# Optimization experiments

Hardware: AMD Instinct MI355X
Metric: run time of the kernel (lower is better)

## Reference

```python
import math
import jax
import jax.numpy as jnp
from jax import lax
import numpy as np


D_MODEL = 1024
BATCH = 4
SEQ = 4096
DEPTH = 2
DEC_BATCH = 2
DEC_SEQ = 16384

GRID_W = 64
PLE_DIM = 256
D_FF = 2816
QBLK = 128
NORM_EPS = 1e-6
ROPE_THETA = 10000.0
NEG_INF = -1e30

HA = 8
Q_RANK = 256
KV_RANK = 128
NOPE_A = 64
ROPE_A = 32
V_A = 64
QK_A = NOPE_A + ROPE_A

HD = 64
DIL_PAIRS = ((128, 1), (512, 4), (2048, 16))
N_GROUPS_B = 3
HPG_B = 4
N_HEADS_B = N_GROUPS_B * HPG_B
T5_BUCKETS = 32
T5_MAX_DIST = 1024

HC = 8
KVC = 2
GC = HC // KVC

N_BRANCH = 3
A_COLS = Q_RANK + KV_RANK + ROPE_A
B_COLS = 3 * N_HEADS_B * HD
C_COLS = (HC + 2 * KVC) * HD
IN_COLS = A_COLS + B_COLS + C_COLS


def rmsnorm(x, g):
    xf = x.astype(jnp.float32)
    y = xf * lax.rsqrt(jnp.mean(xf * xf, axis=-1, keepdims=True) + NORM_EPS)
    return (y * g.astype(jnp.float32)).astype(x.dtype)


def swiglu(x, w_in, w_out):
    a, b = jnp.split(x @ w_in, 2, axis=-1)
    return (jax.nn.silu(a) * b) @ w_out


def rope(x, pos):
    half = x.shape[-1] // 2
    freqs = (ROPE_THETA ** (-np.arange(half) / half)).astype(np.float32)
    ang = pos.astype(jnp.float32)[:, None] * jnp.asarray(freqs)[None, :]
    cos = jnp.cos(ang)[:, None, :].astype(x.dtype)
    sin = jnp.sin(ang)[:, None, :].astype(x.dtype)
    x1, x2 = x[..., :half], x[..., half:]
    return jnp.concatenate([x1 * cos - x2 * sin, x1 * sin + x2 * cos], axis=-1)


def dense_attn(q, k, v, scale):
    B, S, Hk, G, dk = q.shape
    nq = S // QBLK
    qb = q.reshape(B, nq, QBLK, Hk, G, dk).transpose(1, 0, 2, 3, 4, 5)

    def one_block(qi):
        s = jnp.einsum('bqhgd,bkhd->bhgqk', qi, k).astype(jnp.float32) * scale
        p = jax.nn.softmax(s, axis=-1).astype(v.dtype)
        return jnp.einsum('bhgqk,bkhd->bqhgd', p, v)

    o = lax.map(one_block, qb)
    return o.transpose(1, 0, 2, 3, 4, 5).reshape(B, S, Hk, G, v.shape[-1])


def t5_bucket(rel):
    nb = T5_BUCKETS // 2
    max_exact = nb // 2
    n = np.abs(rel)
    large = max_exact + (np.log(np.maximum(n, 1) / max_exact) / math.log(T5_MAX_DIST / max_exact) * (nb - max_exact)).astype(np.int32)
    large = np.minimum(large, nb - 1)
    return (rel > 0).astype(np.int32) * nb + np.where(n < max_exact, n, large).astype(np.int32)


def local_attn(q, k, v, bias, R):
    N, L, H, dh = q.shape
    nb = -(-L // R)
    Lp = nb * R
    qp = jnp.pad(q, ((0, 0), (0, Lp - L), (0, 0), (0, 0))).reshape(N, nb, R, H, dh)
    kpad = ((0, 0), (R, Lp - L + R), (0, 0), (0, 0))
    kb = jnp.pad(k, kpad).reshape(N, nb + 2, R, H, dh)
    vb = jnp.pad(v, kpad).reshape(N, nb + 2, R, H, dh)
    kw = jnp.concatenate([kb[:, :-2], kb[:, 1:-1], kb[:, 2:]], axis=2)
    vw = jnp.concatenate([vb[:, :-2], vb[:, 1:-1], vb[:, 2:]], axis=2)
    qpos = np.arange(Lp).reshape(nb, R)[:, :, None]
    kpos = (np.arange(nb)[:, None] * R - R + np.arange(3 * R)[None, :])[:, None, :]
    valid = (np.abs(kpos - qpos) <= R) & (kpos >= 0) & (kpos < L)
    s = jnp.einsum('nbqhd,nbkhd->nbhqk', qp, kw).astype(jnp.float32) * (dh ** -0.5) + bias
    s = jnp.where(jnp.asarray(valid)[None, :, None], s, NEG_INF)
    lse = jax.nn.logsumexp(s, axis=-1)
    p = jnp.exp(s - lse[..., None]).astype(v.dtype)
    o = jnp.einsum('nbhqk,nbkhd->nbqhd', p, vw).reshape(N, Lp, H, dh)[:, :L]
    lse = lse.transpose(0, 1, 3, 2).reshape(N, Lp, H)[:, :L]
    return o, lse


def dilated_group(q, k, v, tab, window, dil):
    B, S, H, dh = q.shape
    R = window // (2 * dil)
    L = S // dil

    def split(t):
        return t.reshape(B, L, dil, H, dh).transpose(0, 2, 1, 3, 4).reshape(B * dil, L, H, dh)

    qi = np.arange(R)[:, None]
    kj = np.arange(3 * R)[None, :]
    bucket = t5_bucket((kj - R - qi) * dil)
    bias = jnp.transpose(tab[bucket], (2, 0, 1)).astype(jnp.float32)
    o, lse = local_attn(split(q), split(k), split(v), bias, R)
    o = o.reshape(B, dil, L, H, dh).transpose(0, 2, 1, 3, 4).reshape(B, S, H, dh)
    lse = lse.reshape(B, dil, L, H).transpose(0, 2, 1, 3).reshape(B, S, H)
    return o, lse


def mla_mixer(a_in, pos, g_cq, g_ckv, w_uq, w_ukv, g_q, g_k):
    B, S, _ = a_in.shape
    c_q = rmsnorm(a_in[..., :Q_RANK], g_cq)
    c_kv = rmsnorm(a_in[..., Q_RANK:Q_RANK + KV_RANK], g_ckv)
    k_rope = a_in[..., Q_RANK + KV_RANK:][:, :, None, :]
    q = (c_q @ w_uq).reshape(B, S, HA, QK_A)
    kv = (c_kv @ w_ukv).reshape(B, S, HA, NOPE_A + V_A)
    q_nope = rmsnorm(q[..., :NOPE_A], g_q[:NOPE_A])
    q_rope = rope(rmsnorm(q[..., NOPE_A:], g_q[NOPE_A:]), pos)
    k_nope = rmsnorm(kv[..., :NOPE_A], g_k[:NOPE_A])
    k_rope = rope(rmsnorm(k_rope, g_k[NOPE_A:]), pos)
    q = jnp.concatenate([q_nope, q_rope], axis=-1)
    k = jnp.concatenate([k_nope, jnp.broadcast_to(k_rope, (B, S, HA, ROPE_A))], axis=-1)
    v = kv[..., NOPE_A:]
    o = dense_attn(q[:, :, :, None, :], k, v, QK_A ** -0.5)
    return o.reshape(B, S, HA * V_A)


def dilated_mixer(b_in, g_q, g_k, rel_bias):
    B, S, _ = b_in.shape
    qkv = b_in.reshape(B, S, 3, N_GROUPS_B, HPG_B, HD)
    q = rmsnorm(qkv[:, :, 0], g_q)
    k = rmsnorm(qkv[:, :, 1], g_k)
    v = qkv[:, :, 2]
    outs = []
    lses = []
    for g, (window, dil) in enumerate(DIL_PAIRS):
        tab = rel_bias[:, g * HPG_B:(g + 1) * HPG_B]
        o, l = dilated_group(q[:, :, g], k[:, :, g], v[:, :, g], tab, window, dil)
        outs.append(o)
        lses.append(l)
    outs = jnp.stack(outs, axis=0)
    lses = jnp.stack(lses, axis=0)
    alpha = jax.nn.softmax(lses, axis=0).astype(outs.dtype)
    o = jnp.sum(alpha[..., None] * outs, axis=0)
    return o.reshape(B, S, HPG_B * HD)


def axial_rope(t, row_pos, col_pos):
    h = t.shape[-1] // 2
    return jnp.concatenate([rope(t[..., :h], row_pos), rope(t[..., h:], col_pos)], axis=-1)


def axial_gqa_mixer(c_in, row_pos, col_pos, g_q, g_k):
    B, S, _ = c_in.shape
    q = c_in[..., :HC * HD].reshape(B, S, HC, HD)
    k = c_in[..., HC * HD:(HC + KVC) * HD].reshape(B, S, KVC, HD)
    v = c_in[..., (HC + KVC) * HD:].reshape(B, S, KVC, HD)
    q = axial_rope(rmsnorm(q, g_q), row_pos, col_pos)
    k = axial_rope(rmsnorm(k, g_k), row_pos, col_pos)
    o = dense_attn(q.reshape(B, S, KVC, GC, HD), k, v, HD ** -0.5)
    return o.reshape(B, S, HC * HD)


def _layer(x, pe, W, i, pos, row_pos, col_pos):
    B, S, _ = x.shape
    x = x + 0.5 * swiglu(rmsnorm(x, W['g_ffn1'][i]), W['w_ffn1_in'][i], W['w_ffn1_out'][i])
    u = rmsnorm(x, W['g_mix'][i])
    proj = u @ W['w_in'][i]
    a_in = proj[..., :A_COLS]
    b_in = proj[..., A_COLS:A_COLS + B_COLS]
    c_in = proj[..., A_COLS + B_COLS:]
    o_a = mla_mixer(a_in, pos, W['g_cq'][i], W['g_ckv'][i], W['w_uq'][i], W['w_ukv'][i], W['g_qa'][i], W['g_ka'][i])
    o_b = dilated_mixer(b_in, W['g_qb'][i], W['g_kb'][i], W['rel_bias'])
    o_c = axial_gqa_mixer(c_in, row_pos, col_pos, W['g_qc'][i], W['g_kc'][i])
    gates = jax.nn.sigmoid(u @ W['w_gate'][i] + W['b_gate'][i]).reshape(B, S, N_BRANCH, D_MODEL)
    merged = (gates[:, :, 0] * (o_a @ W['w_oa'][i])
              + gates[:, :, 1] * (o_b @ W['w_ob'][i])
              + gates[:, :, 2] * (o_c @ W['w_oc'][i]))
    x = x + merged @ W['w_out'][i]
    x = x + 0.5 * swiglu(rmsnorm(x, W['g_ffn2'][i]), W['w_ffn2_in'][i], W['w_ffn2_out'][i])
    g = jax.nn.sigmoid(rmsnorm(x, W['g_ple'][i]) @ W['w_pg'][i])
    return x + g * (pe @ W['w_ple'][i])


def _trunk(x, p, W):
    S = x.shape[1]
    rows = S // GRID_W
    pos = jnp.arange(S, dtype=jnp.int32)
    row_pos = jnp.repeat(jnp.arange(rows, dtype=jnp.int32), GRID_W)
    col_pos = pos % GRID_W
    for i in range(DEPTH):
        x = _layer(x, p[i], W, i, pos, row_pos, col_pos)
    return x


def setup_inputs(seed: int = 0) -> dict:
    key = jax.random.key(seed)
    keys = jax.random.split(key, 32)
    cnt = [0]

    def nk():
        k = keys[cnt[0]]
        cnt[0] += 1
        return k

    def nrm(shape, fan_in):
        return jax.random.normal(nk(), shape, jnp.float32) * (fan_in ** -0.5)

    def gain(shape):
        return 1.0 + 0.05 * jax.random.normal(nk(), shape, jnp.float32)

    L = DEPTH
    return {
        'x_prompt': jax.random.normal(nk(), (BATCH, SEQ, D_MODEL), jnp.float32),
        'x_sample': jax.random.normal(nk(), (DEC_BATCH, DEC_SEQ, D_MODEL), jnp.float32),
        'p_prompt': jax.random.normal(nk(), (DEPTH, BATCH, SEQ, PLE_DIM), jnp.float32),
        'p_sample': jax.random.normal(nk(), (DEPTH, DEC_BATCH, DEC_SEQ, PLE_DIM), jnp.float32),
        'g_ffn1': gain((L, D_MODEL)),
        'w_ffn1_in': nrm((L, D_MODEL, 2 * D_FF), D_MODEL),
        'w_ffn1_out': nrm((L, D_FF, D_MODEL), D_FF),
        'g_mix': gain((L, D_MODEL)),
        'w_in': nrm((L, D_MODEL, IN_COLS), D_MODEL),
        'g_cq': gain((L, Q_RANK)),
        'g_ckv': gain((L, KV_RANK)),
        'w_uq': nrm((L, Q_RANK, HA * QK_A), Q_RANK),
        'w_ukv': nrm((L, KV_RANK, HA * (NOPE_A + V_A)), KV_RANK),
        'g_qa': gain((L, QK_A)),
        'g_ka': gain((L, QK_A)),
        'g_qb': gain((L, HD)),
        'g_kb': gain((L, HD)),
        'rel_bias': 0.5 * jax.random.normal(nk(), (T5_BUCKETS, N_HEADS_B), jnp.float32),
        'g_qc': gain((L, HD)),
        'g_kc': gain((L, HD)),
        'w_gate': nrm((L, D_MODEL, N_BRANCH * D_MODEL), D_MODEL),
        'b_gate': 0.1 * jax.random.normal(nk(), (L, N_BRANCH * D_MODEL), jnp.float32),
        'w_oa': nrm((L, HA * V_A, D_MODEL), HA * V_A),
        'w_ob': nrm((L, HPG_B * HD, D_MODEL), HPG_B * HD),
        'w_oc': nrm((L, HC * HD, D_MODEL), HC * HD),
        'w_out': nrm((L, D_MODEL, D_MODEL), D_MODEL),
        'g_ffn2': gain((L, D_MODEL)),
        'w_ffn2_in': nrm((L, D_MODEL, 2 * D_FF), D_MODEL),
        'w_ffn2_out': nrm((L, D_FF, D_MODEL), D_FF),
        'g_ple': gain((L, D_MODEL)),
        'w_pg': nrm((L, D_MODEL, D_MODEL), D_MODEL),
        'w_ple': nrm((L, PLE_DIM, D_MODEL), PLE_DIM),
    }


def reference(x_prompt, x_sample, p_prompt, p_sample, g_ffn1, w_ffn1_in, w_ffn1_out, g_mix, w_in,
              g_cq, g_ckv, w_uq, w_ukv, g_qa, g_ka, g_qb, g_kb, rel_bias, g_qc, g_kc,
              w_gate, b_gate, w_oa, w_ob, w_oc, w_out, g_ffn2, w_ffn2_in, w_ffn2_out,
              g_ple, w_pg, w_ple):
    W = dict(g_ffn1=g_ffn1, w_ffn1_in=w_ffn1_in, w_ffn1_out=w_ffn1_out, g_mix=g_mix, w_in=w_in,
             g_cq=g_cq, g_ckv=g_ckv, w_uq=w_uq, w_ukv=w_ukv, g_qa=g_qa, g_ka=g_ka,
             g_qb=g_qb, g_kb=g_kb, rel_bias=rel_bias, g_qc=g_qc, g_kc=g_kc,
# ... rest of the reference not shown
```

## Files before the change

kernel.hip:

```cpp
#ifndef DUP
#define DUP -1
#endif
#include <hip/hip_runtime.h>
#include <hip/hip_cooperative_groups.h>
#include <stdint.h>
#include <cstdio>
namespace cg = cooperative_groups;

typedef unsigned short bf16_t;
typedef short bf16x8 __attribute__((ext_vector_type(8)));
typedef float f32x16 __attribute__((ext_vector_type(16)));
typedef float f32x4 __attribute__((ext_vector_type(4)));
typedef float f32x2 __attribute__((ext_vector_type(2)));
typedef unsigned u32x4 __attribute__((ext_vector_type(4)));
typedef unsigned u32x2 __attribute__((ext_vector_type(2)));
typedef __bf16 bf16x2_t __attribute__((ext_vector_type(2)));
#define DI __device__ __forceinline__
#define MFMA(a, b, c) __builtin_amdgcn_mfma_f32_32x32x16_bf16((a), (b), (c), 0, 0, 0)

constexpr int TC = 16384;
constexpr int DM = 1024;
constexpr int DFF = 2816;
constexpr float EPS = 1e-6f;
constexpr float LOG2E = 1.4426950408889634f;
// ... 86 lines not shown
  const int ntk = K >> 6, ntn = N >> 6, nt = ntk * ntn;
  const int tid = tid_(), c = tid & 63, rq = tid >> 6;
  int b0 = (int)blockIdx.x - (rot % (int)gridDim.x); if (b0 < 0) b0 += gridDim.x;
  for (int t = b0; t < nt; t += gridDim.x) {
    const int tn = t / ntk, tk = t - tn * ntk;
    const int n0 = tn << 6, k0 = tk << 6;
    const int sc = map_col(map, n0 + c);
#pragma unroll 4
    for (int r = 0; r < 16; ++r) {
      const int kk = r * 4 + rq;
      float v = 0.f;
      if (sc >= 0) { v = src[(size_t)(k0 + kk) * ld_src + sc]; if (gain) v *= gain[k0 + kk]; }
      lds[c * 65 + kk] = v;
    }
    __syncthreads();
#pragma unroll 4
    for (int r = 0; r < 16; ++r) {
      const int nn = r * 4 + rq;
      dst[(size_t)(n0 + nn) * (K + PADK) + k0 + c] = f2bf(lds[nn * 65 + c]);
    }
    __syncthreads();
  }
}

template <int NJ> DI void zero_acc(f32x16 (&acc)[2][NJ]) {
#pragma unroll
  for (int i = 0; i < 2; ++i)
#pragma unroll
    for (int j = 0; j < NJ; ++j)
#pragma unroll
      for (int r = 0; r < 16; ++r) acc[i][j][r] = 0.f;
}

template <int NJ> DI void gemm_mainloop(const bf16_t* __restrict__ A, int lda, const bf16_t* __restrict__ Bt, int ldb, int K, f32x16 (&acc)[2][NJ], char* lds) {
  const int tid = tid_(), lane = tid & 63, w = tid >> 6, wm = w >> 1, wn = w & 1;
  const int lr = tid >> 3, lc = tid & 7;
  const char* ap = (const char*)A;
  const char* bp = (const char*)Bt;
  const unsigned aoff = (unsigned)(lr * lda + lc * 8) * 2u, boff = (unsigned)(lr * ldb + lc * 8) * 2u;
  const unsigned astep = (unsigned)(32 * lda) * 2u, bstep = (unsigned)(32 * ldb) * 2u;
  constexpr int NB = 2 * NJ;
  u32x4 ra0[4], rb0[NB], ra1[4], rb1[NB];
  const int wofs = lr * LROW + lc * 16;
  const int a_rd = (wm * 64 + (lane & 31)) * LROW + (lane >> 5) * 16;
  const int b_rd = STAGE_OP + (wn * 32 * NJ + (lane & 31)) * LROW + (lane >> 5) * 16;
#define GL1_(RA, RB, i) { RA[i] = *(const u32x4*)(ap + (aoff + (i) * astep)); if ((i) < NB) RB[(i) < NB ? (i) : 0] = *(const u32x4*)(bp + (boff + (i) * bstep)); }
#define LS1_(RA, RB, ST, i) { char* sn_ = lds + (ST) * STAGE; *(u32x4*)(sn_ + wofs + (i) * 32 * LROW) = RA[i]; \
                              if ((i) < NB) *(u32x4*)(sn_ + STAGE_OP + wofs + (i) * 32 * LROW) = RB[(i) < NB ? (i) : 0]; }
#define RF_(ks) { fa0 = *(const bf16x8*)(st_ + a_rd + (ks) * 32); fa1 = *(const bf16x8*)(st_ + a_rd + 32 * LROW + (ks) * 32); \
      _Pragma("unroll") for (int j = 0; j < NJ; ++j) fb[j] = *(const bf16x8*)(st_ + b_rd + j * 32 * LROW + (ks) * 32); }
#define STEP_(ST, DOL, RAL, RBL, DOS, RAS, RBS) { const char* st_ = lds + (ST) * STAGE; \
    bf16x8 fa0, fa1, fb[NJ]; RF_(0); \
    _Pragma("unroll") for (int ks = 0; ks < 4; ++ks) { \
      if (DOL) GL1_(RAL, RBL, ks); \
      const bf16x8 ca0 = fa0, ca1 = fa1; bf16x8 cb[NJ]; \
      _Pragma("unroll") for (int j = 0; j < NJ; ++j) cb[j] = fb[j]; \
      if (ks < 3) RF_(ks + 1); \
      _Pragma("unroll") for (int j = 0; j < NJ; ++j) { acc[0][j] = MFMA(ca0, cb[j], acc[0][j]); acc[1][j] = MFMA(ca1, cb[j], acc[1][j]); } \
      if (DOS) LS1_(RAS, RBS, 1 - (ST), ks); \
      __builtin_amdgcn_sched_barrier(0); } \
    if (DOL) { ap += 128; bp += 128; } }
#pragma unroll
  for (int i = 0; i < 4; ++i) GL1_(ra0, rb0, i);
  ap += 128; bp += 128;
#pragma unroll
  for (int i = 0; i < 4; ++i) GL1_(ra1, rb1, i);
  ap += 128; bp += 128;
// ... 104 lines not shown
      XB_SPIN(xb_ld(&bar[XB_XGEN(b.x)]) == gen, bar);
      __builtin_amdgcn_fence(__ATOMIC_ACQUIRE, "agent");
      asm volatile("s_waitcnt vmcnt(0)" ::: "memory");
    }
  }
  __syncthreads();
}

struct Ctx {
  const Params* p;
  int chunk, layer;
  int S, sshift;
  float* x;
  const float* xin;
  const float* pe0; size_t pe_ls;
  char* ws;
  char* lds;
};
DI bf16_t* wsb(const Ctx& c, size_t off) { return (bf16_t*)(c.ws + off); }
DI float* ss_site(const Ctx& c, int layer, int site) { return (float*)(c.ws + OFF_SS) + ((size_t)layer * 6 + site) * TC; }
DI const bf16_t* wgt(const Ctx& c, size_t off) { return (const bf16_t*)(c.ws + OFF_W) + (size_t)c.layer * W_LAYER + off; }
DI const float* inl(const Ctx& c, int idx, size_t per_layer) { return c.p->in[idx] + (size_t)c.layer * per_layer; }

DI void phase_ffn_in(const Ctx& c, const bf16_t* A, size_t woff, int site) {
  const bf16_t* Bt = wgt(c, woff);
  bf16_t* act = wsb(c, OFF_ACT);
  const float* ss = ss_site(c, c.layer, site);
  float* cl = (float*)c.lds; float* rr = (float*)(c.lds + OFF_RR);
  const int tid = tid_();
  const int xcd_ = blockIdx.x & 7, slot_ = blockIdx.x >> 3, nslot_ = gridDim.x >> 3;
  for (int j_ = slot_; j_ < 16 * 44; j_ += nslot_) {
    const int mt = xcd_ * 16 + (j_ & 15), nt = j_ >> 4;
    f32x16 acc[2][2]; zero_acc<2>(acc);
    gemm_mainloop<2>(A + (size_t)mt * 128 * LDX, LDX, Bt + (size_t)nt * 128 * LDX, LDX, DM, acc, c.lds);
    acc_to_lds<2>(acc, cl);
    if (tid < 128) rr[tid] = rsqrtf(ss[mt * 128 + tid] * (1.0f / DM) + EPS);
    __syncthreads();
    const int c4 = (tid & 15) * 4, r0 = tid >> 4;
#pragma unroll 2
    for (int it = 0; it < 8; ++it) {
      const int row = r0 + 16 * it;
      const float r = rr[row];
      const f32x4 a = *(const f32x4*)(cl + row * CLD + c4);
      const f32x4 b = *(const f32x4*)(cl + row * CLD + 64 + c4);
      float o[4];
#pragma unroll
      for (int e = 0; e < 4; ++e) { const float av = a[e] * r, bv = b[e] * r; o[e] = av * sigmoidf_(av) * bv; }
      u32x2 pq; pq.x = pk2(o[0], o[1]); pq.y = pk2(o[2], o[3]);
      *(u32x2*)(act + (size_t)(mt * 128 + row) * LDACT + nt * 64 + c4) = pq;
    }
    __syncthreads();
  }
}

#if DUP == 300
DI void phase_ffn_probe(const Ctx& c, const bf16_t* A, size_t woff, int site) {
  const bf16_t* Bt = wgt(c, woff);
  bf16_t* act = (bf16_t*)(c.ws + OFF_ACT + (size_t)110 * 1024 * 1024);
  const float* ss = ss_site(c, c.layer, site);
  float* cl = (float*)c.lds; float* rr = (float*)(c.lds + OFF_RR);
  const int tid = tid_();
  const int xcd_ = blockIdx.x & 7, slot_ = blockIdx.x >> 3, nslot_ = gridDim.x >> 3;
  for (int j_ = slot_; j_ < 16 * 44; j_ += nslot_) {
    const int mt = xcd_ * 16 + (j_ & 15), nt = j_ >> 4;
    f32x16 acc[2][2]; zero_acc<2>(acc);
    gemm_mainloop<2>(A + (size_t)(mt & 1) * 128 * LDX, LDX, Bt + (size_t)(nt & 1) * 128 * LDX, LDX, DM, acc, c.lds);
    acc_to_lds<2>(acc, cl);
    if (tid < 128) rr[tid] = rsqrtf(ss[mt * 128 + tid] * (1.0f / DM) + EPS);
    __syncthreads();
    const int c4 = (tid & 15) * 4, r0 = tid >> 4;
#pragma unroll 2
    for (int it = 0; it < 8; ++it) {
      const int row = r0 + 16 * it;
      const float r = rr[row];
      const f32x4 a = *(const f32x4*)(cl + row * CLD + c4);
      const f32x4 b = *(const f32x4*)(cl + row * CLD + 64 + c4);
      float o[4];
#pragma unroll
      for (int e = 0; e < 4; ++e) { const float av = a[e] * r, bv = b[e] * r; o[e] = av * sigmoidf_(av) * bv; }
      u32x2 pq; pq.x = pk2(o[0], o[1]); pq.y = pk2(o[2], o[3]);
      *(u32x2*)(act + (size_t)(mt * 128 + row) * LDACT + nt * 64 + c4) = pq;
    }
    __syncthreads();
  }
}
#endif

DI void phase_resid_gemm(const Ctx& c, const bf16_t* A, int K, size_t woff, float scale, float* ssn) {
  const bf16_t* Bt = wgt(c, woff);
  bf16_t* xb = wsb(c, OFF_XB);
  float* cl = (float*)c.lds;
  const int xcd_ = blockIdx.x & 7, slot_ = blockIdx.x >> 3, nslot_ = gridDim.x >> 3;
  for (int j_ = slot_; j_ < 16 * 8; j_ += nslot_) {
    const int mt = xcd_ * 16 + (j_ & 15), nt = j_ >> 4;
    f32x16 acc[2][2]; zero_acc<2>(acc);
    gemm_mainloop<2>(A + (size_t)mt * 128 * (K + PADK), K + PADK, Bt + (size_t)nt * 128 * (K + PADK), K + PADK, K, acc, c.lds);
    acc_to_lds<2>(acc, cl);
    __syncthreads();
    resid_epilogue<2>(c.x, xb, ssn, mt, nt, cl, scale);
    __syncthreads();
  }
}

DI void load_slot(const float* cl, int row, int col0, float (&v)[64]) {
#pragma unroll
  for (int q = 0; q < 16; ++q) { const f32x4 t = *(const f32x4*)(cl + row * CLD + col0 + q * 4); v[4 * q] = t[0]; v[4 * q + 1] = t[1]; v[4 * q + 2] = t[2]; v[4 * q + 3] = t[3]; }
}
template <int N> DI void store_bf16(bf16_t* dst, const float* v) {
#pragma unroll
  for (int q = 0; q < N / 8; ++q) { u32x4 p; p.x = pk2(v[8 * q], v[8 * q + 1]); p.y = pk2(v[8 * q + 2], v[8 * q + 3]); p.z = pk2(v[8 * q + 4], v[8 * q + 5]); p.w = pk2(v[8 * q + 6], v[8 * q + 7]); *(u32x4*)(dst + 8 * q) = p; }
}
template <int N> DI void rmsnorm_inplace(float* v, const float* __restrict__ g) {
  float s = 0.f;
#pragma unroll
  for (int i = 0; i < N; ++i) s += v[i] * v[i];
  const float r = rsqrtf(s * (1.0f / N) + EPS);
#pragma unroll
  for (int i = 0; i < N; ++i) v[i] = v[i] * r * g[i];
}
DI void rope32(float* v, const f32x2* __restrict__ tab  ) {
#pragma unroll
  for (int i = 0; i < 16; ++i) { const f32x2 cs = tab[i]; const float x1 = v[i], x2 = v[i + 16]; v[i] = x1 * cs.x - x2 * cs.y; v[i + 16] = x1 * cs.y + x2 * cs.x; }
}
DI void vt_write(const float* cl, const float* rr, int col0, int u, bf16_t* dst_row  , int dsh, int L, int pos0) {
  const int d = u & 63, th = u >> 6;
  float v[64];
#pragma unroll
  for (int i = 0; i < 64; ++i) v[i] = cl[(th * 64 + i) * CLD + col0 + d] * rr[th * 64 + i];
  const int p0 = pos0 + th * 64;
  if (dsh == 0) {
    store_bf16<64>(dst_row + p0, v);
  } else if (dsh == 2) {
#pragma unroll
    for (int rr_ = 0; rr_ < 4; ++rr_) {
      float t[16];
#pragma unroll
      for (int a = 0; a < 16; ++a) t[a] = v[4 * a + rr_];
      store_bf16<16>(dst_row + rr_ * L + (p0 >> 2), t);
    }
  } else {
#pragma unroll
    for (int rr_ = 0; rr_ < 16; ++rr_) {
      u32x2 p; p.x = pk2(v[rr_], v[16 + rr_]); p.y = pk2(v[32 + rr_], v[48 + rr_]);
      *(u32x2*)(dst_row + rr_ * L + (p0 >> 4)) = p;
    }
  }
}

DI void phase_proj(const Ctx& c) {
  const bf16_t* A = wsb(c, OFF_XB);
  const bf16_t* Bt = wgt(c, W_IN);
  const float* ss = ss_site(c, c.layer, 1);
  float* ss_cq = ss_site(c, c.layer, 4);
  float* ss_ckv = ss_site(c, c.layer, 5);
  float* cl = (float*)c.lds; float* rr = (float*)(c.lds + OFF_RR);
  const f32x2* rope = (const f32x2*)(c.ws + OFF_ROPE);
  const int tid0 = tid_();
  const int S = c.S, sshift = c.sshift;
  const int xcd_ = blockIdx.x & 7, slot_ = blockIdx.x >> 3, nslot_ = gridDim.x >> 3;
  for (int j_ = slot_; j_ < 16 * 28; j_ += nslot_) {
    const int mt = xcd_ * 16 + (j_ & 15), nt = j_ >> 4;
    f32x16 acc[2][2]; zero_acc<2>(acc);
    gemm_mainloop<2>(A + (size_t)mt * 128 * LDX, LDX, Bt + (size_t)nt * 128 * LDX, LDX, DM, acc, c.lds);
    acc_to_lds<2>(acc, cl);
    const int tid = tid_(), half = __builtin_amdgcn_readfirstlane(tid >> 7), u = tid & 127;
    if (tid < 128) rr[tid] = rsqrtf(ss[mt * 128 + tid] * (1.0f / DM) + EPS);
    __syncthreads();
    const int slot = nt * 2 + half, col0 = half * 64;
    const int tl0 = mt * 128, seq = tl0 >> sshift, pos0 = tl0 & (S - 1);
    const bool is_vb = (slot >= 31 && slot < 43), is_vc = (slot == 53 || slot == 54);
    if (is_vb) {
      const int hb = slot - 31, dsh = 2 * (hb >> 2);
      bf16_t* dst = wsb(c, OFF_VTB) + ((size_t)(seq * 12 + hb) * 64 + (u & 63)) * (S + 64);
      vt_write(cl, rr, col0, u, dst, dsh, S >> dsh, pos0);
    } else if (is_vc) {
      const int hv = slot - 53;
      bf16_t* dst = wsb(c, OFF_VTC) + ((size_t)(seq * 2 + hv) * 64 + (u & 63)) * (S + 64);
      vt_write(cl, rr, col0, u, dst, 0, S, pos0);
    } else if (slot < 55) {
      const int row = u, tl = tl0 + row, pos = pos0 + row;
      const float r = rr[row];
      float v[64];
      load_slot(cl, row, col0, v);
#pragma unroll
      for (int i = 0; i < 64; ++i) v[i] *= r;
      if (slot < 6) {
        float s = 0.f;
#pragma unroll
        for (int i = 0; i < 64; ++i) s += v[i] * v[i];
        if (slot < 4) { store_bf16<64>(wsb(c, OFF_CQ) + (size_t)tl * LDCQ + slot * 64, v); atomicAdd(ss_cq + tl, s); }
        else { store_bf16<64>(wsb(c, OFF_CKV) + (size_t)tl * LDCKV + (slot - 4) * 64, v); atomicAdd(ss_ckv + tl, s); }
      } else if (slot == 6) {
        rmsnorm_inplace<32>(v, inl(c, 14, 96) + 64);
        rope32(v, rope + (size_t)pos * 16);
        bf16_t* dst = wsb(c, OFF_KA) + ((size_t)(seq * 8) * S + pos) * 96 + 64;
#pragma unroll
// ... 4 lines not shown
        rmsnorm_inplace<64>(v, inl(c, isq ? 15 : 16, 64));
        const int srow = (pos & ((1 << dsh) - 1)) * L + (pos >> dsh);
        bf16_t* dst = wsb(c, isq ? OFF_QB : OFF_KB) + ((size_t)(seq * 12 + hb) * S + srow) * 64;
        store_bf16<64>(dst, v);
      } else {
        const bool isq = slot < 51;
        rmsnorm_inplace<64>(v, inl(c, isq ? 18 : 19, 64));
        bf16_t* dst = isq ? wsb(c, OFF_QC) + ((size_t)(seq * 8 + (slot - 43)) * S + pos) * 64
                          : wsb(c, OFF_KC) + ((size_t)(seq * 2 + (slot - 51)) * S + pos) * 64;
        asm volatile("" ::: "memory");
        rope32(v, rope + (size_t)(pos >> 6) * 16);
        store_bf16<32>(dst, v);
        asm volatile("" ::: "memory");
        rope32(v + 32, rope + (size_t)(pos & 63) * 16);
        store_bf16<32>(dst + 32, v + 32);
      }
    }
    __syncthreads();
  }
}

DI void phase_mlaup(const Ctx& c) {
  const float* ss_cq = ss_site(c, c.layer, 4);
  const float* ss_ckv = ss_site(c, c.layer, 5);
  float* cl = (float*)c.lds; float* rr = (float*)(c.lds + OFF_RR);
  const f32x2* rope = (const f32x2*)(c.ws + OFF_ROPE);
  const int tid0 = tid_();
  const int S = c.S, sshift = c.sshift;
  const int xcd_ = blockIdx.x & 7, slot_ = blockIdx.x >> 3, nslot_ = gridDim.x >> 3;
  for (int j_ = slot_; j_ < 16 * 14; j_ += nslot_) {
    const int mt = xcd_ * 16 + (j_ & 15), nt = j_ >> 4;
    const bool isq = nt < 6;
    f32x16 acc[2][2]; zero_acc<2>(acc);
    if (isq) gemm_mainloop<2>(wsb(c, OFF_CQ) + (size_t)mt * 128 * LDCQ, LDCQ, wgt(c, W_UQ) + (size_t)nt * 128 * LDCQ, LDCQ, 256, acc, c.lds);
    else gemm_mainloop<2>(wsb(c, OFF_CKV) + (size_t)mt * 128 * LDCKV, LDCKV, wgt(c, W_UKV) + (size_t)(nt - 6) * 128 * LDCKV, LDCKV, 128, acc, c.lds);
    acc_to_lds<2>(acc, cl);
    const int tid = tid_(), half = __builtin_amdgcn_readfirstlane(tid >> 7), u = tid & 127;
    if (tid < 128) rr[tid] = isq ? rsqrtf(ss_cq[mt * 128 + tid] * (1.0f / 256) + EPS) : rsqrtf(ss_ckv[mt * 128 + tid] * (1.0f / 128) + EPS);
    __syncthreads();
    const int col0 = half * 64;
    const int tl0 = mt * 128, seq = tl0 >> sshift, pos0 = tl0 & (S - 1);
    if (!isq && nt >= 10) {
      const int hv = (nt - 10) * 2 + half;
      bf16_t* dst = wsb(c, OFF_VTA) + ((size_t)(seq * 8 + hv) * 64 + (u & 63)) * (S + 64);
      vt_write(cl, rr, col0, u, dst, 0, S, pos0);
    } else {
      const int row = u, pos = pos0 + row;
      const float r = rr[row];
      float v[64];
      load_slot(cl, row, col0, v);
#pragma unroll
      for (int i = 0; i < 64; ++i) v[i] *= r;
      if (isq && nt < 4) {
        const int hh = nt * 2 + half;
        rmsnorm_inplace<64>(v, inl(c, 13, 96));
        store_bf16<64>(wsb(c, OFF_QA) + ((size_t)(seq * 8 + hh) * S + pos) * 96, v);
      } else if (isq) {
        const int h0 = ((nt - 4) * 2 + half) * 2;
        rmsnorm_inplace<32>(v, inl(c, 13, 96) + 64);
        rmsnorm_inplace<32>(v + 32, inl(c, 13, 96) + 64);
        rope32(v, rope + (size_t)pos * 16);
        rope32(v + 32, rope + (size_t)pos * 16);
        store_bf16<32>(wsb(c, OFF_QA) + ((size_t)(seq * 8 + h0) * S + pos) * 96 + 64, v);
        store_bf16<32>(wsb(c, OFF_QA) + ((size_t)(seq * 8 + h0 + 1) * S + pos) * 96 + 64, v + 32);
      } else {
        const int hh = (nt - 6) * 2 + half;
        rmsnorm_inplace<64>(v, inl(c, 14, 96));
        store_bf16<64>(wsb(c, OFF_KA) + ((size_t)(seq * 8 + hh) * S + pos) * 96, v);
// ... 333 lines not shown

DI void phase_combine(const Ctx& c) {
  const bf16_t* obg = wsb(c, OFF_OBG);
  const float* lse = (const float*)(c.ws + OFF_LSE);
  bf16_t* ob = wsb(c, OFF_OB);
  const int total = TC * 4 * 8;
  for (int idx = blockIdx.x * NTHREADS + tid_(); idx < total; idx += gridDim.x * NTHREADS) {
    const int d8 = idx & 7, j = (idx >> 3) & 3, tl = idx >> 5;
    const float l0 = lse[tl * 12 + j], l1 = lse[tl * 12 + 4 + j], l2 = lse[tl * 12 + 8 + j];
    const float mx = fmaxf(l0, fmaxf(l1, l2));
    float w0 = __expf(l0 - mx), w1 = __expf(l1 - mx), w2 = __expf(l2 - mx);
    const float inv = 1.0f / (w0 + w1 + w2);
    w0 *= inv; w1 *= inv; w2 *= inv;
    const u32x4 a = *(const u32x4*)(obg + (size_t)tl * 768 + j * 64 + d8 * 8);
    const u32x4 b = *(const u32x4*)(obg + (size_t)tl * 768 + (4 + j) * 64 + d8 * 8);
    const u32x4 d = *(const u32x4*)(obg + (size_t)tl * 768 + (8 + j) * 64 + d8 * 8);
    u32x4 r;
#pragma unroll
    for (int e = 0; e < 4; ++e) {
      const float lo = w0 * __uint_as_float(a[e] << 16) + w1 * __uint_as_float(b[e] << 16) + w2 * __uint_as_float(d[e] << 16);
      const float hi = w0 * __uint_as_float(a[e] & 0xffff0000u) + w1 * __uint_as_float(b[e] & 0xffff0000u) + w2 * __uint_as_float(d[e] & 0xffff0000u);
      r[e] = pk2(lo, hi);
    }
    *(u32x4*)(ob + (size_t)tl * LDOB + j * 64 + d8 * 8) = r;
  }
}

DI void phase_merge(const Ctx& c) {
  const bf16_t* xb = wsb(c, OFF_XB);
  const float* ss = ss_site(c, c.layer, 1);
  const float* bgate = inl(c, 21, 3072);
  bf16_t* mrg = wsb(c, OFF_MRG);
  float* cl = (float*)c.lds; float* rr = (float*)(c.lds + OFF_RR);
  const int tid = tid_(), lane = tid & 63, w = tid >> 6, wm = w >> 1, wn = w & 1, h = lane >> 5, cc = lane & 31;
  const int xcd_ = blockIdx.x & 7, slot_ = blockIdx.x >> 3, nslot_ = gridDim.x >> 3;
  for (int j_ = slot_; j_ < 16 * 16; j_ += nslot_) {
    const int mt = xcd_ * 16 + (j_ & 15), nt = j_ >> 4;
    __syncthreads();
    if (tid < 128) rr[tid] = rsqrtf(ss[mt * 128 + tid] * (1.0f / DM) + EPS);
    f32x16 macc[2][1]; zero_acc<1>(macc);
#pragma unroll 1
    for (int k = 0; k < 3; ++k) {
      f32x16 gacc[2][1]; zero_acc<1>(gacc);
      gemm_mainloop<1>(xb + (size_t)mt * 128 * LDX, LDX, wgt(c, W_GATE) + (size_t)(k * 1024 + nt * 64) * LDX, LDX, DM, gacc, c.lds);
      const float bv = bgate[k * 1024 + nt * 64 + wn * 32 + cc];
#pragma unroll
      for (int i = 0; i < 2; ++i)
#pragma unroll
        for (int r = 0; r < 16; ++r) {
          const float rv = rr[wm * 64 + i * 32 + (r & 3) + 8 * (r >> 2) + 4 * h];
          gacc[i][0][r] = sigmoidf_(gacc[i][0][r] * rv + bv);
        }
      f32x16 acc[2][1]; zero_acc<1>(acc);
      const int Kk = (k == 1) ? 256 : 512;
      const bf16_t* Ao = wsb(c, k == 0 ? OFF_OA : (k == 1 ? OFF_OB : OFF_OC));
      const bf16_t* Wo = wgt(c, k == 0 ? W_OA : (k == 1 ? W_OB : W_OC));
      gemm_mainloop<1>(Ao + (size_t)mt * 128 * (Kk + PADK), Kk + PADK, Wo + (size_t)nt * 64 * (Kk + PADK), Kk + PADK, Kk, acc, c.lds);
#pragma unroll
      for (int i = 0; i < 2; ++i)
#pragma unroll
        for (int r = 0; r < 16; ++r) macc[i][0][r] += gacc[i][0][r] * acc[i][0][r];
    }
    acc_to_lds<1>(macc, cl);
    __syncthreads();
    const int c4 = (tid & 15) * 4, r0 = tid >> 4;
#pragma unroll 4
    for (int it = 0; it < 8; ++it) {
      const int row = r0 + 16 * it;
      const f32x4 v = *(const f32x4*)(cl + row * CLD + c4);
      u32x2 p; p.x = pk2(v[0], v[1]); p.y = pk2(v[2], v[3]);
      *(u32x2*)(mrg + (size_t)(mt * 128 + row) * LDX + nt * 64 + c4) = p;
    }
    __syncthreads();
  }
}

DI void phase_ple(const Ctx& c) {
  const bf16_t* xb = wsb(c, OFF_XB);
  const float* ss = ss_site(c, c.layer, 3);
  float* ssn = ss_site(c, c.layer + 1, 0);
  const bf16_t* peb = wsb(c, OFF_PEB) + (size_t)c.layer * TC * LDPE;
  float* cl = (float*)c.lds; float* rr = (float*)(c.lds + OFF_RR);
  const int tid = tid_(), lane = tid & 63, w = tid >> 6, wm = w >> 1, h = lane >> 5;
  const int xcd_ = blockIdx.x & 7, slot_ = blockIdx.x >> 3, nslot_ = gridDim.x >> 3;
  for (int j_ = slot_; j_ < 16 * 16; j_ += nslot_) {
    const int mt = xcd_ * 16 + (j_ & 15), nt = j_ >> 4;
    if (tid < 128) rr[tid] = rsqrtf(ss[mt * 128 + tid] * (1.0f / DM) + EPS);
    f32x16 g[2][1]; zero_acc<1>(g);
    gemm_mainloop<1>(xb + (size_t)mt * 128 * LDX, LDX, wgt(c, W_PG) + (size_t)nt * 64 * LDX, LDX, DM, g, c.lds);
#pragma unroll
    for (int i = 0; i < 2; ++i)
#pragma unroll
      for (int r = 0; r < 16; ++r) {
        const float rv = rr[wm * 64 + i * 32 + (r & 3) + 8 * (r >> 2) + 4 * h];
        g[i][0][r] = sigmoidf_(g[i][0][r] * rv);
      }
    f32x16 acc[2][1]; zero_acc<1>(acc);
    gemm_mainloop<1>(peb + (size_t)mt * 128 * LDPE, LDPE, wgt(c, W_PLE) + (size_t)nt * 64 * LDPE, LDPE, 256, acc, c.lds);
#pragma unroll
    for (int i = 0; i < 2; ++i)
#pragma unroll
      for (int r = 0; r < 16; ++r) acc[i][0][r] *= g[i][0][r];
    acc_to_lds<1>(acc, cl);
    __syncthreads();
    resid_epilogue<1>(c.x, wsb(c, OFF_XB2), ssn, mt, nt, cl, 1.0f);
    __syncthreads();
  }
}

DI void phase_prologue(const Params& p, char* lds) {
  float* tl = (float*)lds;
  bf16_t* W = (bf16_t*)(p.ws + OFF_W);
  int rot = 0;
  for (int L = 0; L < 2; ++L) {
    bf16_t* wl = W + (size_t)L * W_LAYER;
    transpose_mat(p.in[5] + (size_t)L * 1024 * 5632, 5632, wl + W_FFN1_IN, 5632, 1024, p.in[4] + L * 1024, 1, tl, rot); rot += 88 * 16;
    transpose_mat(p.in[6] + (size_t)L * 2816 * 1024, 1024, wl + W_FFN1_OUT, 1024, 2816, nullptr, 0, tl, rot); rot += 16 * 44;
    transpose_mat(p.in[8] + (size_t)L * 1024 * 3488, 3488, wl + W_IN, 3584, 1024, p.in[7] + L * 1024, 2, tl, rot); rot += 56 * 16;
    transpose_mat(p.in[20] + (size_t)L * 1024 * 3072, 3072, wl + W_GATE, 3072, 1024, p.in[7] + L * 1024, 0, tl, rot); rot += 48 * 16;
    transpose_mat(p.in[11] + (size_t)L * 256 * 768, 768, wl + W_UQ, 768, 256, p.in[9] + L * 256, 3, tl, rot); rot += 12 * 4;
    transpose_mat(p.in[12] + (size_t)L * 128 * 1024, 1024, wl + W_UKV, 1024, 128, p.in[10] + L * 128, 4, tl, rot); rot += 16 * 2;
    transpose_mat(p.in[22] + (size_t)L * 512 * 1024, 1024, wl + W_OA, 1024, 512, nullptr, 0, tl, rot); rot += 16 * 8;
    transpose_mat(p.in[23] + (size_t)L * 256 * 1024, 1024, wl + W_OB, 1024, 256, nullptr, 0, tl, rot); rot += 16 * 4;
    transpose_mat(p.in[24] + (size_t)L * 512 * 1024, 1024, wl + W_OC, 1024, 512, nullptr, 0, tl, rot); rot += 16 * 8;
    transpose_mat(p.in[25] + (size_t)L * 1024 * 1024, 1024, wl + W_OUT, 1024, 1024, nullptr, 0, tl, rot); rot += 16 * 16;
    transpose_mat(p.in[27] + (size_t)L * 1024 * 5632, 5632, wl + W_FFN2_IN, 5632, 1024, p.in[26] + L * 1024, 1, tl, rot); rot += 88 * 16;
    transpose_mat(p.in[28] + (size_t)L * 2816 * 1024, 1024, wl + W_FFN2_OUT, 1024, 2816, nullptr, 0, tl, rot); rot += 16 * 44;
    transpose_mat(p.in[30] + (size_t)L * 1024 * 1024, 1024, wl + W_PG, 1024, 1024, p.in[29] + L * 1024, 0, tl, rot); rot += 16 * 16;
    transpose_mat(p.in[31] + (size_t)L * 256 * 1024, 1024, wl + W_PLE, 1024, 256, nullptr, 0, tl, rot); rot += 16 * 4;
  }
  const int gtid = blockIdx.x * NTHREADS + tid_(), gn = gridDim.x * NTHREADS;
  f32x2* rope = (f32x2*)(p.ws + OFF_ROPE);
  for (int idx = gtid; idx < 16384 * 16; idx += gn) {
    const int pos = idx >> 4, i = idx & 15;
    const float freq = (float)pow(10000.0, -(double)i / 16.0);
    const float ang = (float)pos * freq;
    f32x2 cs; cs.x = (float)cos((double)ang); cs.y = (float)sin((double)ang);
    rope[idx] = cs;
// ... 117 lines not shown
```

Baseline: 16.17 ms.

## Widen gate/PLE tiles to 128 columns with direct global-to-LDS GEMM loads

Adds a GEMM mainloop that stages operands straight from global memory into swizzled LDS through global_load_lds, double-buffered, and uses it for the gated-merge and PLE phases. Those phases move from 128x64 to 128x128 output tiles, which halves the tile count and the redundant reloads of the A operand. Sigmoid gates are packed to bf16 pairs to hold register pressure down. The wider tiles and bf16 gate storage raise register use and lower gate precision, and may reduce occupancy or load balance across blocks.

```diff
diff --git a/kernel.hip b/kernel.hip
--- a/kernel.hip
+++ b/kernel.hip
@@ -142,7 +142,51 @@
       for (int r = 0; r < 16; ++r) acc[i][j][r] = 0.f;
 }
 
-template <int NJ> DI void gemm_mainloop(const bf16_t* __restrict__ A, int lda, const bf16_t* __restrict__ Bt, int ldb, int K, f32x16 (&acc)[2][NJ], char* lds) {
+constexpr int GSTG_B = 128 * 128;
+constexpr int GSTG = 2 * GSTG_B;
+template <int NJ> DI void gemm_mainloop_glds(const bf16_t* __restrict__ A, int lda, const bf16_t* __restrict__ Bt, int ldb, int K, f32x16 (&acc)[2][NJ], char* lds) {
+  const int tid = tid_(), lane = tid & 63, w = __builtin_amdgcn_readfirstlane(tid >> 6), wm = w >> 1, wn = w & 1;
+  const int ql = lane & 31, h = lane >> 5;
+  const int sw_s = (4 * (w & 1) + (lane >> 4)) & 7;
+  const int csrc = (lane & 7) ^ sw_s;
+  const char* ap = (const char*)A;
+  const char* bp = (const char*)Bt;
+  const unsigned aoff = (unsigned)((8 * w + (lane >> 3)) * lda + csrc * 8) * 2u, boff = (unsigned)((8 * w + (lane >> 3)) * ldb + csrc * 8) * 2u;
+  const unsigned astep = (unsigned)(32 * lda) * 2u, bstep = (unsigned)(32 * ldb) * 2u;
+  constexpr int NB = 2 * NJ;
+  const int sw_r = (ql >> 1) & 7;
+  int a_rd[4], b_rd[4];
+#pragma unroll
+  for (int ks = 0; ks < 4; ++ks) { const int pos = ((2 * ks + h) ^ sw_r) * 16; a_rd[ks] = (wm * 64 + ql) * 128 + pos; b_rd[ks] = GSTG_B + (wn * 32 * NJ + ql) * 128 + pos; }
+#define GSTAGE_(ST) { char* sb_ = lds + (ST) * GSTG + w * 1024; \
+    _Pragma("unroll") for (int i_ = 0; i_ < 4; ++i_) __builtin_amdgcn_global_load_lds((const unsigned*)(ap + (aoff + i_ * astep)), (unsigned*)(sb_ + i_ * 4096), 16, 0, 0); \
+    _Pragma("unroll") for (int i_ = 0; i_ < NB; ++i_) __builtin_amdgcn_global_load_lds((const unsigned*)(bp + (boff + i_ * bstep)), (unsigned*)(sb_ + GSTG_B + i_ * 4096), 16, 0, 0); \
+    ap += 128; bp += 128; }
+  GSTAGE_(0);
+  asm volatile("s_waitcnt vmcnt(0)" ::: "memory");
+  __syncthreads();
+  const int nk = K >> 6;
+  for (int kt = 0; kt < nk; ++kt) {
+    const int cur = kt & 1;
+    if (kt + 1 < nk) GSTAGE_(cur ^ 1);
+    const char* st_ = lds + cur * GSTG;
+#pragma unroll
+    for (int ks = 0; ks < 4; ++ks) {
+      const bf16x8 a0 = *(const bf16x8*)(st_ + a_rd[ks]);
+      const bf16x8 a1 = *(const bf16x8*)(st_ + a_rd[ks] + 4096);
+#pragma unroll
+      for (int j = 0; j < NJ; ++j) {
+        const bf16x8 b = *(const bf16x8*)(st_ + b_rd[ks] + j * 4096);
+        acc[0][j] = MFMA(a0, b, acc[0][j]); acc[1][j] = MFMA(a1, b, acc[1][j]);
+      }
+    }
+    asm volatile("s_waitcnt vmcnt(0)" ::: "memory");
+    __syncthreads();
+  }
+#undef GSTAGE_
+}
+
+template <int NJ> DI void gemm_mainloop_reg(const bf16_t* __restrict__ A, int lda, const bf16_t* __restrict__ Bt, int ldb, int K, f32x16 (&acc)[2][NJ], char* lds) {
   const int tid = tid_(), lane = tid & 63, w = tid >> 6, wm = w >> 1, wn = w & 1;
   const int lr = tid >> 3, lc = tid & 7;
   const char* ap = (const char*)A;
@@ -313,7 +357,7 @@
   for (int j_ = slot_; j_ < 16 * 44; j_ += nslot_) {
     const int mt = xcd_ * 16 + (j_ & 15), nt = j_ >> 4;
     f32x16 acc[2][2]; zero_acc<2>(acc);
-    gemm_mainloop<2>(A + (size_t)mt * 128 * LDX, LDX, Bt + (size_t)nt * 128 * LDX, LDX, DM, acc, c.lds);
+    gemm_mainloop_reg<2>(A + (size_t)mt * 128 * LDX, LDX, Bt + (size_t)nt * 128 * LDX, LDX, DM, acc, c.lds);
     acc_to_lds<2>(acc, cl);
     if (tid < 128) rr[tid] = rsqrtf(ss[mt * 128 + tid] * (1.0f / DM) + EPS);
     __syncthreads();
@@ -345,7 +389,7 @@
   for (int j_ = slot_; j_ < 16 * 44; j_ += nslot_) {
     const int mt = xcd_ * 16 + (j_ & 15), nt = j_ >> 4;
     f32x16 acc[2][2]; zero_acc<2>(acc);
-    gemm_mainloop<2>(A + (size_t)(mt & 1) * 128 * LDX, LDX, Bt + (size_t)(nt & 1) * 128 * LDX, LDX, DM, acc, c.lds);
+    gemm_mainloop_reg<2>(A + (size_t)(mt & 1) * 128 * LDX, LDX, Bt + (size_t)(nt & 1) * 128 * LDX, LDX, DM, acc, c.lds);
     acc_to_lds<2>(acc, cl);
     if (tid < 128) rr[tid] = rsqrtf(ss[mt * 128 + tid] * (1.0f / DM) + EPS);
     __syncthreads();
@@ -375,7 +419,7 @@
   for (int j_ = slot_; j_ < 16 * 8; j_ += nslot_) {
     const int mt = xcd_ * 16 + (j_ & 15), nt = j_ >> 4;
     f32x16 acc[2][2]; zero_acc<2>(acc);
-    gemm_mainloop<2>(A + (size_t)mt * 128 * (K + PADK), K + PADK, Bt + (size_t)nt * 128 * (K + PADK), K + PADK, K, acc, c.lds);
+    gemm_mainloop_reg<2>(A + (size_t)mt * 128 * (K + PADK), K + PADK, Bt + (size_t)nt * 128 * (K + PADK), K + PADK, K, acc, c.lds);
     acc_to_lds<2>(acc, cl);
     __syncthreads();
     resid_epilogue<2>(c.x, xb, ssn, mt, nt, cl, scale);
@@ -442,7 +486,7 @@
   for (int j_ = slot_; j_ < 16 * 28; j_ += nslot_) {
     const int mt = xcd_ * 16 + (j_ & 15), nt = j_ >> 4;
     f32x16 acc[2][2]; zero_acc<2>(acc);
-    gemm_mainloop<2>(A + (size_t)mt * 128 * LDX, LDX, Bt + (size_t)nt * 128 * LDX, LDX, DM, acc, c.lds);
+    gemm_mainloop_reg<2>(A + (size_t)mt * 128 * LDX, LDX, Bt + (size_t)nt * 128 * LDX, LDX, DM, acc, c.lds);
     acc_to_lds<2>(acc, cl);
     const int tid = tid_(), half = __builtin_amdgcn_readfirstlane(tid >> 7), u = tid & 127;
     if (tid < 128) rr[tid] = rsqrtf(ss[mt * 128 + tid] * (1.0f / DM) + EPS);
@@ -513,8 +557,8 @@
     const int mt = xcd_ * 16 + (j_ & 15), nt = j_ >> 4;
     const bool isq = nt < 6;
     f32x16 acc[2][2]; zero_acc<2>(acc);
-    if (isq) gemm_mainloop<2>(wsb(c, OFF_CQ) + (size_t)mt * 128 * LDCQ, LDCQ, wgt(c, W_UQ) + (size_t)nt * 128 * LDCQ, LDCQ, 256, acc, c.lds);
-    else gemm_mainloop<2>(wsb(c, OFF_CKV) + (size_t)mt * 128 * LDCKV, LDCKV, wgt(c, W_UKV) + (size_t)(nt - 6) * 128 * LDCKV, LDCKV, 128, acc, c.lds);
+    if (isq) gemm_mainloop_reg<2>(wsb(c, OFF_CQ) + (size_t)mt * 128 * LDCQ, LDCQ, wgt(c, W_UQ) + (size_t)nt * 128 * LDCQ, LDCQ, 256, acc, c.lds);
+    else gemm_mainloop_reg<2>(wsb(c, OFF_CKV) + (size_t)mt * 128 * LDCKV, LDCKV, wgt(c, W_UKV) + (size_t)(nt - 6) * 128 * LDCKV, LDCKV, 128, acc, c.lds);
     acc_to_lds<2>(acc, cl);
     const int tid = tid_(), half = __builtin_amdgcn_readfirstlane(tid >> 7), u = tid & 127;
     if (tid < 128) rr[tid] = isq ? rsqrtf(ss_cq[mt * 128 + tid] * (1.0f / 256) + EPS) : rsqrtf(ss_ckv[mt * 128 + tid] * (1.0f / 128) + EPS);
@@ -914,44 +958,61 @@
   const float* bgate = inl(c, 21, 3072);
   bf16_t* mrg = wsb(c, OFF_MRG);
   float* cl = (float*)c.lds; float* rr = (float*)(c.lds + OFF_RR);
-  const int tid = tid_(), lane = tid & 63, w = tid >> 6, wm = w >> 1, wn = w & 1, h = lane >> 5, cc = lane & 31;
   const int xcd_ = blockIdx.x & 7, slot_ = blockIdx.x >> 3, nslot_ = gridDim.x >> 3;
-  for (int j_ = slot_; j_ < 16 * 16; j_ += nslot_) {
+  for (int j_ = slot_; j_ < 16 * 8; j_ += nslot_) {
     const int mt = xcd_ * 16 + (j_ & 15), nt = j_ >> 4;
     __syncthreads();
-    if (tid < 128) rr[tid] = rsqrtf(ss[mt * 128 + tid] * (1.0f / DM) + EPS);
-    f32x16 macc[2][1]; zero_acc<1>(macc);
+    { const int t0 = tid_(); if (t0 < 128) rr[t0] = rsqrtf(ss[mt * 128 + t0] * (1.0f / DM) + EPS); }
+    f32x16 macc[2][2]; zero_acc<2>(macc);
 #pragma unroll 1
     for (int k = 0; k < 3; ++k) {
-      f32x16 gacc[2][1]; zero_acc<1>(gacc);
-      gemm_mainloop<1>(xb + (size_t)mt * 128 * LDX, LDX, wgt(c, W_GATE) + (size_t)(k * 1024 + nt * 64) * LDX, LDX, DM, gacc, c.lds);
-      const float bv = bgate[k * 1024 + nt * 64 + wn * 32 + cc];
-#pragma unroll
-      for (int i = 0; i < 2; ++i)
-#pragma unroll
-        for (int r = 0; r < 16; ++r) {
-          const float rv = rr[wm * 64 + i * 32 + (r & 3) + 8 * (r >> 2) + 4 * h];
-          gacc[i][0][r] = sigmoidf_(gacc[i][0][r] * rv + bv);
+      unsigned gp[2][2][8];
+      {
+        f32x16 gacc[2][2]; zero_acc<2>(gacc);
+        gemm_mainloop_glds<2>(xb + (size_t)mt * 128 * LDX, LDX, wgt(c, W_GATE) + (size_t)(k * 1024 + nt * 128) * LDX, LDX, DM, gacc, c.lds);
+        const int tid = tid_(), lane = tid & 63, w = tid >> 6, wm = w >> 1, wn = w & 1, h = lane >> 5, cc = lane & 31;
+#pragma unroll
+        for (int j = 0; j < 2; ++j) {
+          const float bv = bgate[k * 1024 + nt * 128 + wn * 64 + j * 32 + cc];
+#pragma unroll
+          for (int i = 0; i < 2; ++i)
+#pragma unroll
+            for (int r2 = 0; r2 < 8; ++r2) {
+              const int ra = 2 * r2, rb = 2 * r2 + 1;
+              const float r_a = rr[wm * 64 + i * 32 + (ra & 3) + 8 * (ra >> 2) + 4 * h];
+              const float r_b = rr[wm * 64 + i * 32 + (rb & 3) + 8 * (rb >> 2) + 4 * h];
+              gp[i][j][r2] = pk2(sigmoidf_(gacc[i][j][ra] * r_a + bv), sigmoidf_(gacc[i][j][rb] * r_b + bv));
+            }
         }
-      f32x16 acc[2][1]; zero_acc<1>(acc);
-      const int Kk = (k == 1) ? 256 : 512;
-      const bf16_t* Ao = wsb(c, k == 0 ? OFF_OA : (k == 1 ? OFF_OB : OFF_OC));
-      const bf16_t* Wo = wgt(c, k == 0 ? W_OA : (k == 1 ? W_OB : W_OC));
-      gemm_mainloop<1>(Ao + (size_t)mt * 128 * (Kk + PADK), Kk + PADK, Wo + (size_t)nt * 64 * (Kk + PADK), Kk + PADK, Kk, acc, c.lds);
-#pragma unroll
-      for (int i = 0; i < 2; ++i)
-#pragma unroll
-        for (int r = 0; r < 16; ++r) macc[i][0][r] += gacc[i][0][r] * acc[i][0][r];
-    }
-    acc_to_lds<1>(macc, cl);
-    __syncthreads();
-    const int c4 = (tid & 15) * 4, r0 = tid >> 4;
+      }
+      {
+        f32x16 acc[2][2]; zero_acc<2>(acc);
+        const int Kk = (k == 1) ? 256 : 512;
+        const bf16_t* Ao = wsb(c, k == 0 ? OFF_OA : (k == 1 ? OFF_OB : OFF_OC));
+        const bf16_t* Wo = wgt(c, k == 0 ? W_OA : (k == 1 ? W_OB : W_OC));
+        gemm_mainloop_glds<2>(Ao + (size_t)mt * 128 * (Kk + PADK), Kk + PADK, Wo + (size_t)nt * 128 * (Kk + PADK), Kk + PADK, Kk, acc, c.lds);
+#pragma unroll
+        for (int i = 0; i < 2; ++i)
+#pragma unroll
+          for (int j = 0; j < 2; ++j)
+#pragma unroll
+            for (int r2 = 0; r2 < 8; ++r2) {
+              const unsigned g2 = gp[i][j][r2];
+              macc[i][j][2 * r2] += __uint_as_float(g2 << 16) * acc[i][j][2 * r2];
+              macc[i][j][2 * r2 + 1] += __uint_as_float(g2 & 0xffff0000u) * acc[i][j][2 * r2 + 1];
+            }
+      }
+    }
+    acc_to_lds<2>(macc, cl);
+    __syncthreads();
+    const int tid = tid_();
+    const int c4 = (tid & 31) * 4, r0 = tid >> 5;
 #pragma unroll 4
-    for (int it = 0; it < 8; ++it) {
-      const int row = r0 + 16 * it;
+    for (int it = 0; it < 16; ++it) {
+      const int row = r0 + 8 * it;
       const f32x4 v = *(const f32x4*)(cl + row * CLD + c4);
       u32x2 p; p.x = pk2(v[0], v[1]); p.y = pk2(v[2], v[3]);
-      *(u32x2*)(mrg + (size_t)(mt * 128 + row) * LDX + nt * 64 + c4) = p;
+      *(u32x2*)(mrg + (size_t)(mt * 128 + row) * LDX + nt * 128 + c4) = p;
     }
     __syncthreads();
   }
@@ -965,27 +1026,40 @@
   float* cl = (float*)c.lds; float* rr = (float*)(c.lds + OFF_RR);
   const int tid = tid_(), lane = tid & 63, w = tid >> 6, wm = w >> 1, h = lane >> 5;
   const int xcd_ = blockIdx.x & 7, slot_ = blockIdx.x >> 3, nslot_ = gridDim.x >> 3;
-  for (int j_ = slot_; j_ < 16 * 16; j_ += nslot_) {
+  for (int j_ = slot_; j_ < 16 * 8; j_ += nslot_) {
     const int mt = xcd_ * 16 + (j_ & 15), nt = j_ >> 4;
     if (tid < 128) rr[tid] = rsqrtf(ss[mt * 128 + tid] * (1.0f / DM) + EPS);
-    f32x16 g[2][1]; zero_acc<1>(g);
-    gemm_mainloop<1>(xb + (size_t)mt * 128 * LDX, LDX, wgt(c, W_PG) + (size_t)nt * 64 * LDX, LDX, DM, g, c.lds);
+    unsigned gp[2][2][8];
+    {
+      f32x16 g[2][2]; zero_acc<2>(g);
+      gemm_mainloop_glds<2>(xb + (size_t)mt * 128 * LDX, LDX, wgt(c, W_PG) + (size_t)nt * 128 * LDX, LDX, DM, g, c.lds);
+#pragma unroll
+      for (int i = 0; i < 2; ++i)
+#pragma unroll
+        for (int j = 0; j < 2; ++j)
+#pragma unroll
+          for (int r2 = 0; r2 < 8; ++r2) {
+            const int ra = 2 * r2, rb = 2 * r2 + 1;
+            const float r_a = rr[wm * 64 + i * 32 + (ra & 3) + 8 * (ra >> 2) + 4 * h];
+            const float r_b = rr[wm * 64 + i * 32 + (rb & 3) + 8 * (rb >> 2) + 4 * h];
+            gp[i][j][r2] = pk2(sigmoidf_(g[i][j][ra] * r_a), sigmoidf_(g[i][j][rb] * r_b));
+          }
+    }
+    f32x16 acc[2][2]; zero_acc<2>(acc);
+    gemm_mainloop_glds<2>(peb + (size_t)mt * 128 * LDPE, LDPE, wgt(c, W_PLE) + (size_t)nt * 128 * LDPE, LDPE, 256, acc, c.lds);
 #pragma unroll
     for (int i = 0; i < 2; ++i)
 #pragma unroll
-      for (int r = 0; r < 16; ++r) {
-        const float rv = rr[wm * 64 + i * 32 + (r & 3) + 8 * (r >> 2) + 4 * h];
-        g[i][0][r] = sigmoidf_(g[i][0][r] * rv);
-      }
-    f32x16 acc[2][1]; zero_acc<1>(acc);
-    gemm_mainloop<1>(peb + (size_t)mt * 128 * LDPE, LDPE, wgt(c, W_PLE) + (size_t)nt * 64 * LDPE, LDPE, 256, acc, c.lds);
-#pragma unroll
-    for (int i = 0; i < 2; ++i)
-#pragma unroll
-      for (int r = 0; r < 16; ++r) acc[i][0][r] *= g[i][0][r];
-    acc_to_lds<1>(acc, cl);
-    __syncthreads();
-    resid_epilogue<1>(c.x, wsb(c, OFF_XB2), ssn, mt, nt, cl, 1.0f);
+      for (int j = 0; j < 2; ++j)
+#pragma unroll
+        for (int r2 = 0; r2 < 8; ++r2) {
+          const unsigned g2 = gp[i][j][r2];
+          acc[i][j][2 * r2] *= __uint_as_float(g2 << 16);
+          acc[i][j][2 * r2 + 1] *= __uint_as_float(g2 & 0xffff0000u);
+        }
+    acc_to_lds<2>(acc, cl);
+    __syncthreads();
+    resid_epilogue<2>(c.x, wsb(c, OFF_XB2), ssn, mt, nt, cl, 1.0f);
     __syncthreads();
   }
 }
```

After: 15.72 ms. -2.8%, faster.
